# Kernel tuning notes

Hardware: AMD Instinct MI355X
Metric: run time of the kernel (lower is better)

Reference implementation:

```python
import jax, jax.numpy as jnp
from jax import lax

D_MODEL = 1024
BATCH = 1
SEQ = 16384
DEPTH = 4

CHUNK = 64
MEM_LEN = 256
D_MIX = D_MODEL
HEAD_DIM = 64
SSM_WIDTH = D_MIX // 2
SSM_HEADS = SSM_WIDTH // HEAD_DIM
SSM_GROUPS = 2
SSM_STATE = 128
CONV_WIDTH = 4
CONV_DIM = SSM_WIDTH + 2 * SSM_GROUPS * SSM_STATE
SSM_IN = CONV_DIM + SSM_WIDTH + SSM_HEADS
RWKV_WIDTH = D_MIX // 4
RWKV_HEADS = RWKV_WIDTH // HEAD_DIM
DECAY_LORA = 64
AAA_LORA = 64
RWKV_IN = 4 * RWKV_WIDTH + DECAY_LORA + AAA_LORA
XATTN_WIDTH = D_MIX - SSM_WIDTH - RWKV_WIDTH
XATTN_HEADS = XATTN_WIDTH // HEAD_DIM
XATTN_IN = 2 * XATTN_WIDTH
IN_WIDTH = SSM_IN + RWKV_IN + XATTN_IN
NORM_EPS = 1e-6
LNX_EPS = 64e-5
L2_EPS = 1e-12


def rmsnorm(x, w):
    xf = x.astype(jnp.float32)
    y = xf * lax.rsqrt(jnp.mean(xf * xf, axis=-1, keepdims=True) + NORM_EPS)
    return (y * w.astype(jnp.float32)).astype(x.dtype)


def causal_dwconv(u, w, b):
    L = u.shape[1]
    up = jnp.pad(u, ((0, 0), (CONV_WIDTH - 1, 0), (0, 0)))
    out = b
    for j in range(CONV_WIDTH):
        out = out + up[:, j:j + L, :] * w[j]
    return out


def ssd_chunked(xs, dt, A, Bg, Cg):
    b, l, h, p = xs.shape
    g, n = Bg.shape[2], Bg.shape[3]
    nc = l // CHUNK
    rep = h // g
    Bh = jnp.repeat(Bg, rep, axis=2).reshape(b, nc, CHUNK, h, n)
    Ch = jnp.repeat(Cg, rep, axis=2).reshape(b, nc, CHUNK, h, n)
    xdt = (xs * dt[..., None]).reshape(b, nc, CHUNK, h, p)
    a_cs = jnp.cumsum((dt * A).reshape(b, nc, CHUNK, h), axis=2)
    seg = a_cs[:, :, :, None, :] - a_cs[:, :, None, :, :]
    causal = jnp.tril(jnp.ones((CHUNK, CHUNK), dtype=bool))[None, None, :, :, None]
    decay_qs = jnp.exp(jnp.where(causal, seg, -jnp.inf))
    scores = jnp.einsum('bcqhn,bcshn->bcqsh', Ch, Bh) * decay_qs
    y_diag = jnp.einsum('bcqsh,bcshp->bcqhp', scores, xdt)
    decay_to_end = jnp.exp(a_cs[:, :, -1:, :] - a_cs)
    states = jnp.einsum('bcqhn,bcqhp->bchpn', Bh * decay_to_end[..., None], xdt)
    chunk_decay = jnp.exp(a_cs[:, :, -1, :])

    def step(carry, inp):
        st, dec = inp
        return carry * dec[:, :, None, None] + st, carry

    init = jnp.zeros((b, h, p, n), jnp.float32)
    _, prev = lax.scan(step, init, (jnp.moveaxis(states, 1, 0), jnp.moveaxis(chunk_decay, 1, 0)))
    prev = jnp.moveaxis(prev, 0, 1)
    y_off = jnp.einsum('bcqhn,bchpn->bcqhp', Ch * jnp.exp(a_cs)[..., None], prev)
    return (y_diag + y_off).reshape(b, l, h, p)


def mamba2_group(u, conv_w, conv_b, dt_bias, a_log, d_skip, norm_w):
    b, l, _ = u.shape
    xbc = jax.nn.silu(causal_dwconv(u[..., :CONV_DIM], conv_w, conv_b)).astype(jnp.float32)
    z = u[..., CONV_DIM:CONV_DIM + SSM_WIDTH].astype(jnp.float32)
    dt_raw = u[..., CONV_DIM + SSM_WIDTH:].astype(jnp.float32)
    xs = xbc[..., :SSM_WIDTH].reshape(b, l, SSM_HEADS, HEAD_DIM)
    Bg = xbc[..., SSM_WIDTH:SSM_WIDTH + SSM_GROUPS * SSM_STATE].reshape(b, l, SSM_GROUPS, SSM_STATE)
    Cg = xbc[..., SSM_WIDTH + SSM_GROUPS * SSM_STATE:].reshape(b, l, SSM_GROUPS, SSM_STATE)
    dt = jax.nn.softplus(dt_raw + dt_bias.astype(jnp.float32))
    A = -jnp.exp(a_log.astype(jnp.float32))
    y = ssd_chunked(xs, dt, A, Bg, Cg) + d_skip.astype(jnp.float32)[:, None] * xs
    y = y.reshape(b, l, SSM_WIDTH) * jax.nn.silu(z)
    yg = y.reshape(b, l, SSM_GROUPS, SSM_WIDTH // SSM_GROUPS)
    yg = yg * lax.rsqrt(jnp.mean(yg * yg, axis=-1, keepdims=True) + NORM_EPS)
    y = yg.reshape(b, l, SSM_WIDTH) * norm_w.astype(jnp.float32)
    return y.astype(u.dtype)


def rwkv7_recurrence(r, w, k, v, a_vec, b_vec):
    b, l, h, d = r.shape

    def step(S, inp):
        r_t, w_t, k_t, v_t, a_t, b_t = inp
        sa = jnp.einsum('bhij,bhj->bhi', S, a_t)
        S = S * w_t[:, :, None, :] + sa[..., None] * b_t[:, :, None, :] + v_t[..., None] * k_t[:, :, None, :]
        return S, jnp.einsum('bhij,bhj->bhi', S, r_t)

    S0 = jnp.zeros((b, h, d, d), jnp.float32)
    xs = (jnp.moveaxis(r, 1, 0), jnp.moveaxis(w, 1, 0), jnp.moveaxis(k, 1, 0),
          jnp.moveaxis(v, 1, 0), jnp.moveaxis(a_vec, 1, 0), jnp.moveaxis(b_vec, 1, 0))
    _, ys = lax.scan(step, S0, xs)
    return jnp.moveaxis(ys, 0, 1)


def rwkv7_group(u, mu, w0, w2, a0, a2, k_k, k_a, r_k, lnx_w, lnx_b):
    b, l, _ = u.shape
    prev = jnp.pad(u, ((0, 0), (1, 0), (0, 0)))[:, :l, :]
    us = (u + (prev - u) * mu).astype(jnp.float32)
    W = RWKV_WIDTH
    r, k, v, g = us[..., :W], us[..., W:2 * W], us[..., 2 * W:3 * W], us[..., 3 * W:4 * W]
    w_lat = us[..., 4 * W:4 * W + DECAY_LORA]
    a_lat = us[..., 4 * W + DECAY_LORA:]
    w_log = -jax.nn.softplus(-(w0.astype(jnp.float32) + jnp.tanh(w_lat) @ w2.astype(jnp.float32))) - 0.5
    decay = jnp.exp(-jnp.exp(w_log))
    a = jax.nn.sigmoid(a0.astype(jnp.float32) + a_lat @ a2.astype(jnp.float32))
    kk = (k * k_k.astype(jnp.float32)).reshape(b, l, RWKV_HEADS, HEAD_DIM)
    kk = kk / jnp.maximum(jnp.sqrt(jnp.sum(kk * kk, axis=-1, keepdims=True)), L2_EPS)
    k = k * (1.0 + (a - 1.0) * k_a.astype(jnp.float32))
    hs = lambda t: t.reshape(b, l, RWKV_HEADS, HEAD_DIM)
    rh, kh, vh, ah = hs(r), hs(k), hs(v), hs(a)
    y = rwkv7_recurrence(rh, hs(decay), kh, vh, -kk, kk * ah)
    mean = jnp.mean(y, axis=-1, keepdims=True)
    var = jnp.mean(jnp.square(y - mean), axis=-1, keepdims=True)
    y = (y - mean) * lax.rsqrt(var + LNX_EPS)
    y = y * lnx_w.astype(jnp.float32).reshape(RWKV_HEADS, HEAD_DIM) \
        + lnx_b.astype(jnp.float32).reshape(RWKV_HEADS, HEAD_DIM)
    bonus = jnp.sum(rh * kh * r_k.astype(jnp.float32), axis=-1, keepdims=True) * vh
    y = (y + bonus).reshape(b, l, W) * jax.nn.silu(g)
    return y.astype(u.dtype)


def memory_xattn_group(u, mem_k, mem_v):
    b, l, _ = u.shape
    q = u[..., :XATTN_WIDTH].reshape(b, l, XATTN_HEADS, HEAD_DIM)
    g = u[..., XATTN_WIDTH:]
    s = jnp.einsum('blhd,bmhd->bhlm', q.astype(jnp.float32), mem_k.astype(jnp.float32)) * (HEAD_DIM ** -0.5)
    p = jax.nn.softmax(s, axis=-1)
    o = jnp.einsum('bhlm,bmhd->blhd', p, mem_v.astype(jnp.float32)).reshape(b, l, XATTN_WIDTH)
    return (o * jax.nn.silu(g.astype(jnp.float32))).astype(u.dtype)


def setup_inputs(seed: int = 0) -> dict:
    key = jax.random.key(seed)
    ks = jax.random.split(key, 24)
    f32 = jnp.float32
    nrm = lambda k, shape, scale: jax.random.normal(k, shape, f32) * scale
    dt = jnp.exp(jax.random.uniform(ks[8], (DEPTH, SSM_HEADS), f32)
                 * (jnp.log(0.1) - jnp.log(0.001)) + jnp.log(0.001))
    return {
        "x": nrm(ks[0], (BATCH, SEQ, D_MODEL), 1.0),
        "mem": nrm(ks[1], (BATCH, MEM_LEN, D_MODEL), 1.0),
        "mem_norm_w": 1.0 + nrm(ks[2], (D_MODEL,), 0.02),
        "w_mem_kv": nrm(ks[3], (D_MODEL, 2 * XATTN_WIDTH), D_MODEL ** -0.5),
        "pre_norm_w": 1.0 + nrm(ks[4], (DEPTH, D_MODEL), 0.02),
        "w_in": nrm(ks[5], (DEPTH, D_MODEL, IN_WIDTH), D_MODEL ** -0.5),
        "conv_w": nrm(ks[6], (DEPTH, CONV_WIDTH, CONV_DIM), 0.5),
        "conv_b": nrm(ks[7], (DEPTH, CONV_DIM), 0.02),
        "dt_bias": dt + jnp.log(-jnp.expm1(-dt)),
        "a_log": jnp.log(jax.random.uniform(ks[9], (DEPTH, SSM_HEADS), f32, 1.0, 16.0)),
        "d_skip": 1.0 + nrm(ks[10], (DEPTH, SSM_HEADS), 0.1),
        "ssm_norm_w": 1.0 + nrm(ks[11], (DEPTH, SSM_WIDTH), 0.02),
        "shift_mu": jax.random.uniform(ks[12], (DEPTH, RWKV_IN), f32),
        "w0": jax.random.uniform(ks[13], (DEPTH, RWKV_WIDTH), f32, -4.0, 1.0),
        "w2": nrm(ks[14], (DEPTH, DECAY_LORA, RWKV_WIDTH), 0.1),
        "a0": nrm(ks[15], (DEPTH, RWKV_WIDTH), 0.1),
        "a2": nrm(ks[16], (DEPTH, AAA_LORA, RWKV_WIDTH), 0.3 * AAA_LORA ** -0.5),
        "k_k": 0.85 + nrm(ks[17], (DEPTH, RWKV_WIDTH), 0.02),
        "k_a": 1.0 + nrm(ks[18], (DEPTH, RWKV_WIDTH), 0.02),
        "r_k": nrm(ks[19], (DEPTH, RWKV_HEADS, HEAD_DIM), 0.1),
        "lnx_w": 1.0 + nrm(ks[20], (DEPTH, RWKV_WIDTH), 0.02),
        "lnx_b": nrm(ks[21], (DEPTH, RWKV_WIDTH), 0.02),
        "w_out": nrm(ks[22], (DEPTH, D_MIX, D_MODEL), D_MIX ** -0.5),
        "post_norm_w": 1.0 + nrm(ks[23], (DEPTH, D_MODEL), 0.02),
    }


def reference(x, mem, mem_norm_w, w_mem_kv, pre_norm_w, w_in, conv_w, conv_b, dt_bias, a_log,
              d_skip, ssm_norm_w, shift_mu, w0, w2, a0, a2, k_k, k_a, r_k, lnx_w, lnx_b,
              w_out, post_norm_w):
    b = mem.shape[0]
    kv = rmsnorm(mem, mem_norm_w) @ w_mem_kv
    mem_k = kv[..., :XATTN_WIDTH].reshape(b, MEM_LEN, XATTN_HEADS, HEAD_DIM)
    mem_v = kv[..., XATTN_WIDTH:].reshape(b, MEM_LEN, XATTN_HEADS, HEAD_DIM)
    for i in range(DEPTH):
        h = rmsnorm(x, pre_norm_w[i])
        u = h @ w_in[i]
        y_ssm = mamba2_group(u[..., :SSM_IN], conv_w[i], conv_b[i], dt_bias[i], a_log[i],
                             d_skip[i], ssm_norm_w[i])
        y_rwkv = rwkv7_group(u[..., SSM_IN:SSM_IN + RWKV_IN], shift_mu[i], w0[i], w2[i], a0[i],
                             a2[i], k_k[i], k_a[i], r_k[i], lnx_w[i], lnx_b[i])
        y_mem = memory_xattn_group(u[..., SSM_IN + RWKV_IN:], mem_k, mem_v)
        y = jnp.concatenate([y_ssm, y_rwkv, y_mem], axis=-1)
        x = x + rmsnorm(y @ w_out[i], post_norm_w[i])
    return x
```

## Files before the change

### kernel.hip

```cpp
#include <hip/hip_runtime.h>
#include <cstdio>
#include <cstdint>

__device__ __forceinline__ int otid() { int t = threadIdx.x; asm volatile("" : "+v"(t)); return t; }
namespace pg8 {
#define PG8_LAS __attribute__((address_space(3)))
typedef unsigned short bf16_t;
typedef short bf16x8 __attribute__((ext_vector_type(8)));
typedef float f32x4 __attribute__((ext_vector_type(4)));
typedef unsigned u32x4 __attribute__((ext_vector_type(4)));
constexpr int BM = 256, BK = 64, HALF = 128, HTB = HALF * BK * 2  , STAGE_BYTES = 8 * HTB, NXCD = 8, WGM = 8;

__host__ __device__ __forceinline__ int lds_byte(int r, int c) { const int st = (r >> 4) * 2 + (c >> 5), rr = r & 15, cc = c & 31, ob = rr * 64 + cc * 2; return st * 1024 + (ob ^ (((ob >> 9) & 1) << 5)); }
__host__ __device__ __forceinline__ void stage_rc(int b, int& R, int& C) { const int st = b / 1024, sb = b % 1024, swz = sb ^ (((sb >> 9) & 1) << 5); R = (st >> 1) * 16 + swz / 64; C = (st & 1) * 32 + (swz % 64) / 2; }
__host__ __device__ __forceinline__ int perm32(int rho) { const int n = rho >> 4, i = rho & 15; return 8 * (i >> 2) + 4 * n + (i & 3); }

struct Unit { int pm, pn; };
struct Gemm { const bf16_t* A; const bf16_t* Bt; int M, N, K; };

struct StaticOrder {
    int nM, nN, nwg, G, c;
    __host__ __device__ void init(int M, int N, int G_, int c_) { nM = M / BM; nN = N / BM; nwg = nM * nN; G = G_; c = c_; }
    __host__ __device__ bool next(int i, Unit& u) const {
        const long L = (long)i * G + c; if (L >= nwg) return false;
// ... 544 lines not shown
    float L0 = 0.f, L1 = 0.f, Dt = 1.f;
#pragma unroll
    for (int k = 0; k < 32; ++k) { const float d = cdS[seg * 32 + k]; L0 = L0 * d + bf2f(v[k] & 0xffffu); L1 = L1 * d + bf2f(v[k] >> 16); Dt *= d; }
    segL[seg * 128 + pi * 2] = L0; segL[seg * 128 + pi * 2 + 1] = L1; if (pi == 0) segD[seg] = Dt;
    BAR_LDS();
    float c0 = 0.f, c1 = 0.f;
    for (int s2 = 0; s2 < seg; ++s2) { const float d = segD[s2]; c0 = c0 * d + segL[s2 * 128 + pi * 2]; c1 = c1 * d + segL[s2 * 128 + pi * 2 + 1]; }
#pragma unroll
    for (int k = 0; k < 32; ++k) { const float d = cdS[seg * 32 + k]; const unsigned o = f2bf(c0) | (f2bf(c1) << 16);
        c0 = c0 * d + bf2f(v[k] & 0xffffu); c1 = c1 * d + bf2f(v[k] >> 16);
        *(unsigned*)(ST + (size_t)(seg * 32 + k) * 65536 + e0) = o; }
    BAR_LDS();
}
constexpr int S3_LDS = 3072 + (2 * 64 * 136 + 4 * 64 * 72 + 8 * 32 * 72) * 2;
__device__ __forceinline__ void stage_ssd_s3(const Params& P, int l, LAS unsigned char* lds, int first, int stride, int end) {
    const int tid = otid(), lane = tid & 63, wave = tid >> 6, quad = lane >> 4, l15 = lane & 15;
    LAS float* dtS = (LAS float*)lds; LAS float* acS = dtS + 256; LAS float* red = acS + 256;
    LAS bf16* Cn = (LAS bf16*)(lds + 3072); LAS bf16* Bn = Cn + 64 * 136; LAS bf16* XT = Bn + 64 * 136; LAS bf16* SCw = XT + 4 * 64 * 72 + wave * 32 * 72;
    const bf16* U = (const bf16*)(P.ws + WS_U); bf16* Y = (bf16*)(P.ws + WS_H);
    const int hh = wave >> 1, qh = wave & 1;
    const int tseg = tid & 7, cg = tid >> 3; const int kind = cg < 32 ? 0 : (cg < 48 ? 1 : 2);
    const int j0 = kind == 0 ? cg * 8 : (kind == 1 ? (cg - 32) * 8 : (cg - 48) * 8);
#define S3_COL(it) (kind == 0 ? C_XS + ((it) & 1) * 256 + j0 : (kind == 1 ? C_B + ((it) & 1) * 128 + j0 : C_C + ((it) & 1) * 128 + j0))
#define S3_RAW(it) (tid < 256 ? bf2f(U[(size_t)(((it) >> 1) * 64 + (tid & 63)) * NU + C_DT + ((it) & 1) * 4 + (tid >> 6)]) : 0.f)
    bf16x8 rows[11]; float raw = S3_RAW(first);
    conv_issue(U, (first >> 1) * 64 + tseg * 8, S3_COL(first), rows);
    LAS float* cwS = (LAS float*)(lds + S3_LDS);
    conv_weights(PBP(P, PB_CONVW) + (size_t)l * 4 * 1024, PBP(P, PB_CONVB) + l * 1024, S3_COL(first), cwS, tid);
    LAS float* nwS = cwS + 2560; if (tid < 256) nwS[tid] = PBP(P, PB_SSMNW)[l * 512 + (first & 1) * 256 + tid];
    BAR_LDS();
    const int hq = l * 8 + (first & 1) * 4 + ((tid >> 6) & 3); const float dtb = PBP(P, PB_DTB)[hq], Aneg = -__expf(PBP(P, PB_ALOG)[hq]);
    const float dsk = PBP(P, PB_DSKIP)[l * 8 + (first & 1) * 4 + hh];
    for (int item = first; item < end; item += stride) {
    const int c = item >> 1, g = item & 1, t0 = c * 64, h = g * 4 + hh;
    u32x2 zz[2][4];
#pragma unroll
    for (int qb = 0; qb < 2; ++qb)
#pragma unroll
        for (int pb = 0; pb < 4; ++pb) zz[qb][pb] = *(const u32x2*)(U + (size_t)(t0 + qh * 32 + qb * 16 + l15) * NU + C_Z + h * 64 + pb * 16 + quad * 4);
    {   float o[8][8];
        conv_math(rows, t0 + tseg * 8, cwS, cg, o);
        ssd_dt(dtb, Aneg, raw, dtS, acS, tid);
        {   const int nx = item + stride < end ? item + stride : item;
            raw = S3_RAW(nx); conv_issue(U, (nx >> 1) * 64 + tseg * 8, S3_COL(nx), rows); }
        BAR_LDS();
        if (kind == 0) { const int hh2 = j0 >> 6, p0 = j0 & 63;
#pragma unroll
            for (int k = 0; k < 8; ++k) { float v[8];
#pragma unroll
                for (int tok = 0; tok < 8; ++tok) v[tok] = o[tok][k] * dtS[hh2 * 64 + tseg * 8 + tok];
                *(LAS bf16x8*)(XT + (hh2 * 64 + p0 + k) * 72 + tseg * 8) = pack8(v); }
        } else { LAS bf16* dst = (kind == 1 ? Bn : Cn) + (tseg * 8) * 136 + j0;
#pragma unroll
            for (int tok = 0; tok < 8; ++tok) *(LAS bf16x8*)(dst + tok * 136) = pack8(o[tok]); }
    }
    const bf16* ST = (const bf16*)(P.ws + WS_ST) + ((size_t)(c * 8 + h) * 64) * 128;
    bf16x8 pf[4][4];
#pragma unroll
    for (int pb = 0; pb < 4; ++pb)
#pragma unroll
        for (int ks = 0; ks < 4; ++ks) pf[pb][ks] = *(const bf16x8*)(ST + (size_t)(pb * 16 + l15) * 128 + ks * 32 + quad * 8);
    BAR_LDS();
#pragma unroll
    for (int qb = 0; qb < 2; ++qb)
#pragma unroll
        for (int sb = 0; sb < 4; ++sb) { f32x4 acc = (f32x4){0.f, 0.f, 0.f, 0.f};
// ... 127 lines not shown
        float oA[8], oR[8], oK[8], oB[8];
#pragma unroll
        for (int jj = 0; jj < 8; ++jj) { float base = 0.f, LC = 0.f;
#pragma unroll
            for (int w2 = 0; w2 < 8; ++w2) { const float tv = tot[w2 * 64 + ch0 + jj]; base += w2 < wave ? tv : 0.f; LC += tv; }
            const float L = Lc[jj] + base; const float kk = kkn[jj] * inv, b = kk * aS[jj];
            const float eL = __expf(L), eiL = __expf(-L), eh = __expf(LC - L);
            oA[jj] = -kk * __expf(L - lw[jj]); oR[jj] = rr[jj] * eL; oK[jj] = k2[jj] * eiL; oB[jj] = b * eiL;
            VT[(ch0 + jj) * 72 + t] = (bf16)f2bf(vv[jj]); KhT[(ch0 + jj) * 72 + t] = (bf16)f2bf(k2[jj] * eh); BhT[(ch0 + jj) * 72 + t] = (bf16)f2bf(b * eh);
            if (t == 63) wCs[ch0 + jj] = __expf(LC); }
        *(LAS bf16x8*)(At + t * 72 + ch0) = pack8(oA); *(LAS bf16x8*)(Rt + t * 72 + ch0) = pack8(oR); *(LAS bf16x8*)(Kt + t * 72 + ch0) = pack8(oK); *(LAS bf16x8*)(Bt + t * 72 + ch0) = pack8(oB);
    }
    BAR_LDS();
    {   const int mat = wave >> 1, half = wave & 1;
        const LAS bf16* Am = mat < 2 ? At : Rt; const LAS bf16* Bm = (mat == 0 || mat == 3) ? Bt : Kt;
        LAS bf16* Ob = mat == 1 ? Mak : (mat == 2 ? Mrk : Mrb);
#pragma unroll
        for (int tbi = 0; tbi < 2; ++tbi)
#pragma unroll
            for (int sb = 0; sb < 4; ++sb) { const int tb = half * 2 + tbi; f32x4 acc = (f32x4){0.f, 0.f, 0.f, 0.f};
                if (sb <= tb) {
#pragma unroll
                    for (int ks = 0; ks < 2; ++ks) acc = MFMA16(ld_frag(Am, 72, tb * 16, ks * 32, lane), ld_frag(Bm, 72, sb * 16, ks * 32, lane), acc); }
#pragma unroll
                for (int r = 0; r < 4; ++r) { const int t = tb * 16 + quad * 4 + r, s_ = sb * 16 + l15;
                    const bool keep = mat < 2 ? (s_ < t) : (s_ <= t); const float val = keep ? acc[r] : 0.f;
                    if (mat == 0) { Mab[t * 68 + s_] = val; Moff[t * 72 + s_] = (bf16)(sb < tb ? f2bf(val) : 0u); } else Ob[t * 72 + s_] = (bf16)f2bf(val); } }
    }
    BAR_LDS();
    if (wave == 0) {
        for (int e = lane; e < 320; e += 64) *(LAS u32x4v*)(Tb + e * 8) = (u32x4v){0u, 0u, 0u, 0u};
        const int b = quad, cc = l15;
        unsigned ma = (unsigned)(uintptr_t)(Mab + (16 * b) * 68 + 16 * b); asm volatile("" : "+v"(ma)); const LAS float* Mv = (const LAS float*)(uintptr_t)ma;
        float x[16];
#pragma unroll
        for (int t = 0; t < 16; ++t) { float a = t == cc ? 1.f : 0.f;
#pragma unroll
            for (int s_ = 0; s_ < t; ++s_) a += Mv[t * 68 + s_] * x[s_];
            asm volatile("" : "+v"(a) :: "memory");
            x[t] = a; }
#pragma unroll
        for (int t = 0; t < 16; ++t) Tb[(b * 16 + t) * 40 + cc] = (bf16)f2bf(x[t]);
    } else {
        for (int tile = wave - 1; tile < 16; tile += 7) { const int tb = tile >> 2, ib = tile & 3; f32x4 acc = (f32x4){0.f, 0.f, 0.f, 0.f};
#pragma unroll
            for (int ks = 0; ks < 2; ++ks) acc = MFMA16(ld_frag(Mak, 72, tb * 16, ks * 32, lane), ld_frag(VT, 72, ib * 16, ks * 32, lane), acc);
#pragma unroll
            for (int r = 0; r < 4; ++r) RHS2[(tb * 16 + quad * 4 + r) * 68 + ib * 16 + l15] = acc[r]; }
    }
    BAR_LDS();
    {   LAS bf16* XTw = (wave < 4 ? X1T : X2T) + (wave & 3) * 16 * 72; LAS bf16* Rp = (LAS bf16*)(lds + RW_RPT) + wave * 512;
        for (int e = lane; e < 144; e += 64) *(LAS u32x4v*)(XTw + e * 8) = (u32x4v){0u, 0u, 0u, 0u};
        *(LAS u32x4v*)(Rp + lane * 8) = (u32x4v){0u, 0u, 0u, 0u};
#pragma unroll
        for (int b = 0; b < 4; ++b) {
            f32x4 acc;
#pragma unroll
            for (int r = 0; r < 4; ++r) { const int t = 16 * b + quad * 4 + r; acc[r] = wave < 4 ? bf2f(At[t * 72 + wave * 16 + l15]) : RHS2[t * 68 + (wave - 4) * 16 + l15]; }
            asm volatile("s_waitcnt lgkmcnt(0)" ::: "memory");
            if (b >= 1) acc = MFMA16(ld_frag(Moff, 72, 16 * b, 0, lane), ld_frag(XTw, 72, 0, 0, lane), acc);
            if (b == 3) acc = MFMA16(ld_frag(Moff, 72, 48, 32, lane), ld_frag(XTw, 72, 0, 32, lane), acc);
            *(LAS u32x2*)(Rp + l15 * 32 + quad * 4) = pack4(acc[0], acc[1], acc[2], acc[3]);
            asm volatile("s_waitcnt lgkmcnt(0)" ::: "memory");
            const f32x4 xb = MFMA16(ld_frag(Tb + b * 640, 40, 0, 0, lane), ld_frag(Rp, 32, 0, 0, lane), ((f32x4){0.f, 0.f, 0.f, 0.f}));
            *(LAS u32x2*)(XTw + l15 * 72 + 16 * b + quad * 4) = pack4(xb[0], xb[1], xb[2], xb[3]);
            asm volatile("s_waitcnt lgkmcnt(0)" ::: "memory");
        }
    }
    BAR_LDS();
    {   const int mat = wave >> 1, half = wave & 1;
        bf16* Q1g = (bf16*)(P.ws + WS_Q1) + (size_t)pi * 4096; bf16* Y0g = (bf16*)(P.ws + WS_Y0) + (size_t)pi * 4096;
        bf16* PcTg = (bf16*)(P.ws + WS_PCT) + (size_t)pi * 4096; bf16* Gcg = (bf16*)(P.ws + WS_GC) + (size_t)pi * 4096;
// ... 82 lines not shown
    for (int s0 = 0; s0 < nsteps; s0 += 8) {
        u32x4v pt[8], gf[8][2];
#pragma unroll
        for (int s_ = 0; s_ < 8; ++s_) { const int sg = s0 + s_;
            pt[s_] = (u32x4v){0u, 0u, 0u, 0u}; gf[s_][0] = pt[s_]; gf[s_][1] = pt[s_];
            if (sg < nsteps) {
                const bool grp = sg < gI; const size_t idx = grp ? (size_t)(sg * 4 + h) : (size_t)((gI * 16 + sg - gI) * 4 + h);
                const bf16* ptp = (const bf16*)(P.ws + (grp ? WS_PGT : WS_PCT)) + idx * 4096; const bf16* gp = (const bf16*)(P.ws + (grp ? WS_GG : WS_GC)) + idx * 4096 + (rb * 64 + lane) * 16;
                pt[s_] = *(const u32x4v*)(ptp + tid * 8);
                if (wave < 4) { gf[s_][0] = *(const u32x4v*)gp; gf[s_][1] = *(const u32x4v*)(gp + 8); } } }
        BAR_LDS();
#pragma unroll
        for (int s_ = 0; s_ < 8; ++s_) *(LAS u32x4v*)(PTs + s_ * 4608 + (tid >> 3) * 72 + (tid & 7) * 8) = pt[s_];
        BAR_LDS();
        if (wave < 4) {
#pragma unroll
            for (int s_ = 0; s_ < 8; ++s_) { const int sg = s0 + s_;
                if (sg < nsteps) {
                    if (sg >= gI) {
                        const int quad = lane >> 4, l15 = lane & 15;
#pragma unroll
                        for (int jb = 0; jb < 4; ++jb) *(LAS u32x2*)(Sb + l15 * 72 + jb * 16 + quad * 4) = pack4(acc[jb][0], acc[jb][1], acc[jb][2], acc[jb][3]);
                        asm volatile("s_waitcnt lgkmcnt(0)" ::: "memory");
                        bf16* S0g = (bf16*)(P.ws + WS_S0) + (size_t)((gI * 16 + sg - gI) * 4 + h) * 4096 + (rb * 16 + (lane >> 2)) * 64 + (lane & 3) * 16;
                        const LAS bf16* sp = Sb + (lane >> 2) * 72 + (lane & 3) * 16;
                        *(u32x4v*)S0g = *(const LAS u32x4v*)sp; *(u32x4v*)(S0g + 8) = *(const LAS u32x4v*)(sp + 8);
                        asm volatile("s_waitcnt lgkmcnt(0)" ::: "memory"); }
                    chain_step(acc, PTs + s_ * 4608, Sb, gf[s_], true, lane); } }
        }
    }
    BAR_LDS();
}

__device__ __forceinline__ void stage_rwkv_y(const Params& P, int l, int wt, int lane) {
    const int pi = wt >> 2, tb = wt & 3, c = pi >> 2, h = pi & 3, quad = lane >> 4, l15 = lane & 15;
    const bf16* S0g = (const bf16*)(P.ws + WS_S0) + (size_t)pi * 4096; const bf16* Q1g = (const bf16*)(P.ws + WS_Q1) + (size_t)pi * 4096; const bf16* Y0g = (const bf16*)(P.ws + WS_Y0) + (size_t)pi * 4096;
    const bf16* U = (const bf16*)(P.ws + WS_U); bf16* Y = (bf16*)(P.ws + WS_H);
    const int tl = tb * 16 + l15, tg = c * 64 + tl;
    const bf16* qp = Q1g + tl * 64 + quad * 8;
    const bf16x8 q0 = *(const bf16x8*)qp, q1 = *(const bf16x8*)(qp + 32);
    f32x4 y[4];
    u32x2 vc[4], vp[4], gc[4], gp[4];
    const bf16* uc = U + (size_t)tg * NU + h * 64 + quad * 4;
#pragma unroll
    for (int ib = 0; ib < 4; ++ib) {
        const u32x2 y0 = *(const u32x2*)(Y0g + tl * 64 + ib * 16 + quad * 4);
        y[ib] = (f32x4){bf2f(y0.x & 0xffffu), bf2f(y0.x >> 16), bf2f(y0.y & 0xffffu), bf2f(y0.y >> 16)};
        vc[ib] = *(const u32x2*)(uc + C_V + ib * 16); gc[ib] = *(const u32x2*)(uc + C_G + ib * 16);
        const bf16* up_ = tg > 0 ? uc - NU : uc;
        vp[ib] = *(const u32x2*)(up_ + C_V + ib * 16); gp[ib] = *(const u32x2*)(up_ + C_G + ib * 16);
        if (tg == 0) { vp[ib] = (u32x2){0u, 0u}; gp[ib] = (u32x2){0u, 0u}; } }
    const float bs = ((const float*)(P.ws + WS_BS))[(size_t)tg * 4 + h];
    const float* mu = PBP(P, PB_MU) + (size_t)l * 1152;
    f32x4 muv[4], mug[4], lnw[4], lnb[4];
#pragma unroll
    for (int ib = 0; ib < 4; ++ib) { const int chn = h * 64 + ib * 16 + quad * 4;
        muv[ib] = *(const f32x4*)(mu + 512 + chn); mug[ib] = *(const f32x4*)(mu + 768 + chn); lnw[ib] = *(const f32x4*)(PBP(P, PB_LNW) + l * 256 + chn); lnb[ib] = *(const f32x4*)(PBP(P, PB_LNB) + l * 256 + chn); }
#pragma unroll
    for (int ib = 0; ib < 4; ++ib) { const bf16* sp = S0g + (ib * 16 + l15) * 64 + quad * 8;
        y[ib] = MFMA16(*(const bf16x8*)sp, q0, y[ib]); y[ib] = MFMA16(*(const bf16x8*)(sp + 32), q1, y[ib]); }
    float s = 0.f;
#pragma unroll
    for (int ib = 0; ib < 4; ++ib) s += (y[ib][0] + y[ib][1]) + (y[ib][2] + y[ib][3]);
    s += __shfl_xor(s, 16); s += __shfl_xor(s, 32);
    const float mean = s * (1.f / 64.f);
    float q = 0.f;
#pragma unroll
    for (int ib = 0; ib < 4; ++ib)
#pragma unroll
        for (int r = 0; r < 4; ++r) { const float d = y[ib][r] - mean; q += d * d; }
    q += __shfl_xor(q, 16); q += __shfl_xor(q, 32);
    const float rstd = rsqrtf(q * (1.f / 64.f) + LNX_EPS);
#pragma unroll
    for (int ib = 0; ib < 4; ++ib) { const int chn = h * 64 + ib * 16 + quad * 4;
        float o[4];
#pragma unroll
        for (int r = 0; r < 4; ++r) {
            const unsigned wv = r < 2 ? vc[ib].x : vc[ib].y, wvp = r < 2 ? vp[ib].x : vp[ib].y, wg = r < 2 ? gc[ib].x : gc[ib].y, wgp = r < 2 ? gp[ib].x : gp[ib].y;
            const float cv = bf2f((r & 1) ? (wv >> 16) : (wv & 0xffffu)), pv = bf2f((r & 1) ? (wvp >> 16) : (wvp & 0xffffu));
            const float cg = bf2f((r & 1) ? (wg >> 16) : (wg & 0xffffu)), pg = bf2f((r & 1) ? (wgp >> 16) : (wgp & 0xffffu));
            const float v = cv + (pv - cv) * muv[ib][r], g = cg + (pg - cg) * mug[ib][r];
            const float yn = (y[ib][r] - mean) * rstd * lnw[ib][r] + lnb[ib][r];
            o[r] = (yn + bs * v) * silu_f(g); }
        *(u32x2*)(Y + (size_t)tg * D + 512 + chn) = pack4(o[0], o[1], o[2], o[3]); }
}

constexpr int SK_KS = 128, SK_LD = 136, SK_BUF = NSK * SK_LD;
constexpr int SK_LDS = 2 * SK_BUF * 2;
__device__ __forceinline__ void stage_skinny(const Params& P, int l, LAS unsigned char* lds, int blk) {
    const int tid = otid(), lane = tid & 63, wave = tid >> 6, quad = lane >> 4, l15 = lane & 15;
    LAS bf16* Bs = (LAS bf16*)lds;
    const bf16* H = (const bf16*)(P.ws + WS_H) + (size_t)(blk * 64 + (wave & 3) * 16 + l15) * D + quad * 8;
    const bf16* W = (const bf16*)(P.ws + WS_WIN) + ((size_t)l * NU + NMAIN) * D;
    const int ct0 = (wave >> 2) * 5, nct = (wave >> 2) ? 4 : 5;
    f32x4 acc[5];
#pragma unroll
    for (int i = 0; i < 5; ++i) acc[i] = (f32x4){0.f, 0.f, 0.f, 0.f};
    u32x4v bp[5]; bf16x8 af[4];
#define SK_LOAD(s_) do { _Pragma("unroll") for (int i = 0; i < 5; ++i) { const int e = tid + i * 512; const int e2 = e < 2304 ? e : 2303; bp[i] = *(const u32x4v*)(W + (size_t)(e2 >> 4) * D + (s_) * SK_KS + (e2 & 15) * 8); } \
        _Pragma("unroll") for (int ks = 0; ks < 4; ++ks) af[ks] = *(const bf16x8*)(H + (s_) * SK_KS + ks * 32); } while (0)
#define SK_STORE(b_) do { _Pragma("unroll") for (int i = 0; i < 5; ++i) { const int e = tid + i * 512; if (e < 2304) *(LAS u32x4v*)(Bs + (b_) * SK_BUF + (e >> 4) * SK_LD + (e & 15) * 8) = bp[i]; } } while (0)
    SK_LOAD(0);
    SK_STORE(0);
    bf16x8 ac[4];
#pragma unroll
    for (int ks = 0; ks < 4; ++ks) ac[ks] = af[ks];
    BAR_LDS();
    for (int s_ = 0; s_ < 8; ++s_) {
        const int sn = s_ + 1 < 8 ? s_ + 1 : 7;
        SK_LOAD(sn);
        const LAS bf16* Bb = Bs + (s_ & 1) * SK_BUF;
#pragma unroll
        for (int i = 0; i < 5; ++i) if (i < nct) {
#pragma unroll
            for (int ks = 0; ks < 4; ++ks) acc[i] = MFMA16(ld_frag(Bb, SK_LD, (ct0 + i) * 16, ks * 32, lane), ac[ks], acc[i]); }
        BAR_LDS();
        SK_STORE((s_ + 1) & 1);
// ... 1 lines not shown
        for (int ks = 0; ks < 4; ++ks) ac[ks] = af[ks];
        BAR_LDS();
    }
    bf16* Uo = (bf16*)(P.ws + WS_U) + (size_t)(blk * 64 + (wave & 3) * 16 + l15) * NU + NMAIN + quad * 4;
#pragma unroll
    for (int i = 0; i < 5; ++i) if (i < nct) *(u32x2*)(Uo + (ct0 + i) * 16) = pack4(acc[i][0], acc[i][1], acc[i][2], acc[i][3]);
#undef SK_LOAD
#undef SK_STORE
}

constexpr int NT = 512;
constexpr int DUP_SUB = -1;
constexpr int REP_XA = 1, REP_S1 = 1, REP_P1 = 1, REP_OUT = 1, REP_SS3 = 1, REP_CMP = 1, REP_Y = 1;
constexpr int LDS_BYTES = 147456, MISC_OFF = LDS_BYTES - 256;
constexpr int CW_BAR = 4096;
static_assert(XA_LDS <= MISC_OFF && S3_LDS + 11264 <= MISC_OFF && S1_LDS + 10240 <= MISC_OFF && RW_END <= MISC_OFF && CH_END <= MISC_OFF && SK_LDS <= MISC_OFF && pg8::STAGE_BYTES <= MISC_OFF, "LDS map");

__global__ void __launch_bounds__(NT, 2) mega_fwd(Params P) {
    extern __shared__ __attribute__((aligned(16))) unsigned char lds_raw[];
    LAS unsigned char* lds_base = (LAS unsigned char*)lds_raw;
    volatile LAS unsigned* MISC = (volatile LAS unsigned*)(lds_base + MISC_OFF);
    const int tid = otid(), wave = __builtin_amdgcn_readfirstlane(tid >> 6), G = gridDim.x, bx = blockIdx.x;
    if (tid < 64) MISC[tid] = 0u;
    __syncthreads();
    XcdBarrier bar = xcd_barrier_post((unsigned*)(P.ws + WS_CTL) + CW_BAR, MISC + 8);
    {
        LAS unsigned char* lds = lds_base; const int gw = bx * 8 + wave, NGW = G * 8;
        stage_blob(P, bx * NT + tid, G * NT);
        for (int it = bx; it < N_PREP_ITEMS; it += G) stage_prep_weights(P, lds, it);
        for (int m = bx; m < MEM_LEN; m += G) stage_memkv(P, lds, m);
        for (int m = gw; m < M; m += NGW) prenorm_row(P.x + (size_t)m * D, P.pre_norm_w, (bf16*)(P.ws + WS_H) + (size_t)m * D, tid & 63);
        xcd_barrier(bar);
    }
    constexpr int PER = 7 + (DUP_SUB >= 0 ? 1 : 0), NPH = 1 + DEPTH * PER;
#pragma unroll 1
    for (int ph = 1; ph < NPH; ++ph) {
        Params Q;
        {   uintptr_t w_ = (uintptr_t)P.ws, o_ = (uintptr_t)P.out, x_ = (uintptr_t)P.x;
            asm volatile("" : "+s"(w_), "+s"(o_), "+s"(x_));
            Q.ws = (unsigned char*)(GAS unsigned char*)w_; Q.out = (float*)(GAS float*)o_; Q.x = (const float*)(GAS const float*)x_; }
        unsigned lds_a = (unsigned)(uintptr_t)lds_base; asm volatile("" : "+s"(lds_a)); LAS unsigned char* lds = (LAS unsigned char*)(uintptr_t)lds_a;
        int bx = blockIdx.x, G = gridDim.x; asm volatile("" : "+s"(bx), "+s"(G));
        const int tid = otid(), wave = __builtin_amdgcn_readfirstlane(tid >> 6), gw = bx * 8 + wave, NGW = G * 8;
        const int l = (ph - 1) / PER, s_ = (ph - 1) % PER, sub = (DUP_SUB >= 0 && s_ > DUP_SUB) ? s_ - 1 : s_;
        if (sub == 0) {
            pg8::Gemm g{(const bf16*)(Q.ws + WS_H), (const bf16*)(Q.ws + WS_WIN) + (size_t)l * NU * D, M, NMAIN, D};
            pg8::StaticOrder S; S.init(M, NMAIN, G, bx);
            pg8::EpiBf16 E{(bf16*)(Q.ws + WS_U), NU};
            pg8::gemm_phase<pg8::EpiBf16, pg8::StaticOrder, true, true>(lds, g, S, E);
            for (int it = bx; it < M / 64; it += G) stage_skinny(Q, l, lds, it);
        } else if (sub == 1) {
            for (int r_ = 0; r_ < REP_XA; ++r_) for (int it = bx; it < (M / 256) * 4; it += G) stage_xattn(Q, lds, it);
            for (int r_ = 0; r_ < REP_S1; ++r_) stage_ssd_s1(Q, l, lds, bx, G, NCHUNK * 2);
            for (int r_ = 0; r_ < REP_P1; ++r_) stage_rwkv_p1(Q, l, lds, bx, G, NCHUNK * 4);
        } else if (sub == 2) {
            if (bx < 64) for (int r_ = 0; r_ < REP_CMP; ++r_) stage_rwkv_compose(Q, lds, bx);
            else for (int it = bx - 64; it < 512; it += G - 64) stage_ssd_scan(Q, lds, it);
        } else if (sub == 3) {
            if (bx < 64) for (int r_ = 0; r_ < REP_OUT; ++r_) stage_rwkv_chain(Q, lds, bx);
            else for (int r_ = 0; r_ < REP_SS3; ++r_) stage_ssd_s3(Q, l, lds, bx - 64, G - 64, NCHUNK * 2);
        } else if (sub == 4) {
            for (int r_ = 0; r_ < REP_Y; ++r_) for (int wt = gw; wt < NCHUNK * 4 * 4; wt += NGW) stage_rwkv_y(Q, l, wt, tid & 63);
        } else if (sub == 5) {
            pg8::Gemm g{(const bf16*)(Q.ws + WS_H), (const bf16*)(Q.ws + WS_WOUT) + (size_t)l * D * D, M, D, D};
            pg8::StaticOrder S; S.init(M, D, G, bx);
            pg8::EpiBf16 E{(bf16*)(Q.ws + WS_U), D};
            pg8::gemm_phase<pg8::EpiBf16, pg8::StaticOrder, true, true>(lds, g, S, E);
        } else {
            const float* xin = l == 0 ? Q.x : Q.out;
            for (int m = gw; m < M; m += NGW)
                post_row((const bf16*)(Q.ws + WS_U) + (size_t)m * D, xin + (size_t)m * D, PBP(Q, PB_POSTNW) + l * D, Q.out + (size_t)m * D,
                         l + 1 < DEPTH ? PBP(Q, PB_PRENW) + (l + 1) * D : nullptr, l + 1 < DEPTH ? (bf16*)(Q.ws + WS_H) + (size_t)m * D : nullptr, tid & 63);
        }
        if (ph + 1 < NPH) { XcdBarrier b2 = bar; asm volatile("" : "+s"(b2.x), "+s"(b2.bar)); xcd_barrier(b2); }
    }
}

extern "C" void kernel_launch(void* const* d_in, const int* in_sizes, int n_in, void* d_out, int out_size, void* d_ws, size_t ws_size, hipStream_t stream) {
    static int grid = 0;
    if (grid == 0) {
        if (n_in != 24 || in_sizes[0] != M * D || out_size != M * D || ws_size < WS_END) { fprintf(stderr, "kernel_launch: unexpected shapes n_in %d in0 %d out %d ws %zu\n", n_in, n_in > 0 ? in_sizes[0] : -1, out_size, ws_size); grid = -1; return; }
        int dev = 0, cus = 0, per_cu = 0;
        if (hipGetDevice(&dev) != hipSuccess || hipDeviceGetAttribute(&cus, hipDeviceAttributeMultiprocessorCount, dev) != hipSuccess) { grid = -1; return; }
        if (hipFuncSetAttribute((const void*)mega_fwd, hipFuncAttributeMaxDynamicSharedMemorySize, LDS_BYTES) != hipSuccess) { fprintf(stderr, "kernel_launch: hipFuncSetAttribute failed\n"); grid = -1; return; }
        if (hipOccupancyMaxActiveBlocksPerMultiprocessor(&per_cu, (const void*)mega_fwd, NT, LDS_BYTES) != hipSuccess || per_cu < 1) fprintf(stderr, "kernel_launch: occupancy query says %d\n", per_cu);
        (void)hipGetLastError();
        grid = cus;
    }
    if (grid < 0) return;
    if (hipMemsetAsync((char*)d_ws + WS_CTL, 0, 1 * MiB, stream) != hipSuccess) return;
    Params P{};
    const float** pp = (const float**)&P;
    for (int i = 0; i < 24; ++i) pp[i] = (const float*)d_in[i];
    P.out = (float*)d_out; P.ws = (unsigned char*)d_ws;
    hipLaunchKernelGGL(mega_fwd, dim3(grid), dim3(NT), LDS_BYTES, stream, P);
}
// ... 1 lines not shown
```

Baseline: 1.692 ms.

## Fold RWKV output stage into chain phase with pipelined LDS-staged loads

Removes the separate RWKV y phase, cutting one grid-wide barrier per layer, and runs the y computation on the 64 blocks that just finished the RWKV chain. The y work is restructured as a software-pipelined sequence where each wave handles two (chunk, head) pairs of four 16-token tiles, with coalesced loads staged through LDS and parameters cached in LDS. It also preloads the triangular matrix row into registers in the compose solve and rematerialises thread indices in the SSD s3 loop. The risk is that the y work now runs only on 64 blocks, which may serialise behind the chain instead of spreading across the whole grid.

```diff
diff --git a/kernel.hip b/kernel.hip
--- a/kernel.hip
+++ b/kernel.hip
@@ -600,6 +600,9 @@
     const int hq = l * 8 + (first & 1) * 4 + ((tid >> 6) & 3); const float dtb = PBP(P, PB_DTB)[hq], Aneg = -__expf(PBP(P, PB_ALOG)[hq]);
     const float dsk = PBP(P, PB_DSKIP)[l * 8 + (first & 1) * 4 + hh];
     for (int item = first; item < end; item += stride) {
+    const int tid = otid(), lane = tid & 63, wave = tid >> 6, quad = lane >> 4, l15 = lane & 15, hh = wave >> 1, qh = wave & 1;
+    const int tseg = tid & 7, cg = tid >> 3; const int kind = cg < 32 ? 0 : (cg < 48 ? 1 : 2); const int j0 = kind == 0 ? cg * 8 : (kind == 1 ? (cg - 32) * 8 : (cg - 48) * 8);
+    LAS bf16* SCw = XT + 4 * 64 * 72 + wave * 32 * 72;
     const int c = item >> 1, g = item & 1, t0 = c * 64, h = g * 4 + hh;
     u32x2 zz[2][4];
 #pragma unroll
@@ -793,12 +796,15 @@
         for (int e = lane; e < 320; e += 64) *(LAS u32x4v*)(Tb + e * 8) = (u32x4v){0u, 0u, 0u, 0u};
         const int b = quad, cc = l15;
         unsigned ma = (unsigned)(uintptr_t)(Mab + (16 * b) * 68 + 16 * b); asm volatile("" : "+v"(ma)); const LAS float* Mv = (const LAS float*)(uintptr_t)ma;
-        float x[16];
+        float x[16], mrow[16][16];
+#pragma unroll
+        for (int t = 1; t < 16; ++t)
+#pragma unroll
+            for (int s_ = 0; s_ < t; ++s_) mrow[t][s_] = Mv[t * 68 + s_];
 #pragma unroll
         for (int t = 0; t < 16; ++t) { float a = t == cc ? 1.f : 0.f;
 #pragma unroll
-            for (int s_ = 0; s_ < t; ++s_) a += Mv[t * 68 + s_] * x[s_];
-            asm volatile("" : "+v"(a) :: "memory");
+            for (int s_ = 0; s_ < t; ++s_) a += mrow[t][s_] * x[s_];
             x[t] = a; }
 #pragma unroll
         for (int t = 0; t < 16; ++t) Tb[(b * 16 + t) * 40 + cc] = (bf16)f2bf(x[t]);
@@ -947,38 +953,46 @@
     BAR_LDS();
 }
 
-__device__ __forceinline__ void stage_rwkv_y(const Params& P, int l, int wt, int lane) {
-    const int pi = wt >> 2, tb = wt & 3, c = pi >> 2, h = pi & 3, quad = lane >> 4, l15 = lane & 15;
-    const bf16* S0g = (const bf16*)(P.ws + WS_S0) + (size_t)pi * 4096; const bf16* Q1g = (const bf16*)(P.ws + WS_Q1) + (size_t)pi * 4096; const bf16* Y0g = (const bf16*)(P.ws + WS_Y0) + (size_t)pi * 4096;
-    const bf16* U = (const bf16*)(P.ws + WS_U); bf16* Y = (bf16*)(P.ws + WS_H);
-    const int tl = tb * 16 + l15, tg = c * 64 + tl;
-    const bf16* qp = Q1g + tl * 64 + quad * 8;
-    const bf16x8 q0 = *(const bf16x8*)qp, q1 = *(const bf16x8*)(qp + 32);
+constexpr int YW_LD = 72, YW_Y0 = 0, YW_V = 16 * YW_LD, YW_G = YW_V + 17 * YW_LD, YW_Q = YW_G + 17 * YW_LD, YW_O = YW_Q + 16 * YW_LD, YW_ELEMS = YW_O + 16 * YW_LD, YW_BYTES = YW_ELEMS * 2;
+struct YS { bf16x8 f[4][2]; };
+__device__ __forceinline__ void y_issue_s(const Params& P, int pi, int lane, YS& S) {
+    const int quad = lane >> 4, l15 = lane & 15; const bf16* S0g = (const bf16*)(P.ws + WS_S0) + (size_t)pi * 4096;
+#pragma unroll
+    for (int ib = 0; ib < 4; ++ib) { const bf16* sp = S0g + (ib * 16 + l15) * 64 + quad * 8; S.f[ib][0] = *(const bf16x8*)sp; S.f[ib][1] = *(const bf16x8*)(sp + 32); }
+}
+struct YL { u32x4v y0[2], q[2], v[3], g[3]; float bs; };
+__device__ __forceinline__ void y_issue(const Params& P, int pi, int tb, int lane, YL& T) {
+    const int c = pi >> 2, h = pi & 3, r8 = lane >> 3, c8 = (lane & 7) * 8, t0 = c * 64 + tb * 16;
+    const bf16* Q1g = (const bf16*)(P.ws + WS_Q1) + (size_t)pi * 4096 + (tb * 16) * 64; const bf16* Y0g = (const bf16*)(P.ws + WS_Y0) + (size_t)pi * 4096 + (tb * 16) * 64;
+    const bf16* U = (const bf16*)(P.ws + WS_U) + h * 64 + c8;
+#pragma unroll
+    for (int k = 0; k < 2; ++k) { T.y0[k] = *(const u32x4v*)(Y0g + (k * 8 + r8) * 64 + c8); T.q[k] = *(const u32x4v*)(Q1g + (k * 8 + r8) * 64 + c8); }
+#pragma unroll
+    for (int k = 0; k < 3; ++k) { int tr = t0 - 1 + k * 8 + r8; tr = tr < 0 ? 0 : (tr > t0 + 15 ? t0 + 15 : tr);
+        T.v[k] = *(const u32x4v*)(U + (size_t)tr * NU + C_V); T.g[k] = *(const u32x4v*)(U + (size_t)tr * NU + C_G); }
+    T.bs = ((const float*)(P.ws + WS_BS))[(size_t)(t0 + (lane & 15)) * 4 + h];
+}
+__device__ __forceinline__ void y_compute(const Params& P, const LAS float* ycs, LAS bf16* ysw, const YS& S, int pi, int tb, int lane, const YL& T) {
+    const int c = pi >> 2, h = pi & 3, quad = lane >> 4, l15 = lane & 15, r8 = lane >> 3, c8 = (lane & 7) * 8, t0 = c * 64 + tb * 16;
+    bf16* Y = (bf16*)(P.ws + WS_H);
+#pragma unroll
+    for (int k = 0; k < 2; ++k) { *(LAS u32x4v*)(ysw + YW_Y0 + (k * 8 + r8) * YW_LD + c8) = T.y0[k]; *(LAS u32x4v*)(ysw + YW_Q + (k * 8 + r8) * YW_LD + c8) = T.q[k]; }
+#pragma unroll
+    for (int k = 0; k < 3; ++k) { const int rr = k * 8 + r8; if (rr < 17) { u32x4v vv = T.v[k], gg = T.g[k];
+            if (t0 == 0 && rr == 0) { vv = (u32x4v){0u, 0u, 0u, 0u}; gg = vv; }
+            *(LAS u32x4v*)(ysw + YW_V + rr * YW_LD + c8) = vv; *(LAS u32x4v*)(ysw + YW_G + rr * YW_LD + c8) = gg; } }
+    asm volatile("s_waitcnt lgkmcnt(0)" ::: "memory");
+    const bf16x8 q0 = ld_frag(ysw + YW_Q, YW_LD, 0, 0, lane), q1 = ld_frag(ysw + YW_Q, YW_LD, 0, 32, lane);
     f32x4 y[4];
-    u32x2 vc[4], vp[4], gc[4], gp[4];
-    const bf16* uc = U + (size_t)tg * NU + h * 64 + quad * 4;
-#pragma unroll
-    for (int ib = 0; ib < 4; ++ib) {
-        const u32x2 y0 = *(const u32x2*)(Y0g + tl * 64 + ib * 16 + quad * 4);
-        y[ib] = (f32x4){bf2f(y0.x & 0xffffu), bf2f(y0.x >> 16), bf2f(y0.y & 0xffffu), bf2f(y0.y >> 16)};
-        vc[ib] = *(const u32x2*)(uc + C_V + ib * 16); gc[ib] = *(const u32x2*)(uc + C_G + ib * 16);
-        const bf16* up_ = tg > 0 ? uc - NU : uc;
-        vp[ib] = *(const u32x2*)(up_ + C_V + ib * 16); gp[ib] = *(const u32x2*)(up_ + C_G + ib * 16);
-        if (tg == 0) { vp[ib] = (u32x2){0u, 0u}; gp[ib] = (u32x2){0u, 0u}; } }
-    const float bs = ((const float*)(P.ws + WS_BS))[(size_t)tg * 4 + h];
-    const float* mu = PBP(P, PB_MU) + (size_t)l * 1152;
-    f32x4 muv[4], mug[4], lnw[4], lnb[4];
-#pragma unroll
-    for (int ib = 0; ib < 4; ++ib) { const int chn = h * 64 + ib * 16 + quad * 4;
-        muv[ib] = *(const f32x4*)(mu + 512 + chn); mug[ib] = *(const f32x4*)(mu + 768 + chn); lnw[ib] = *(const f32x4*)(PBP(P, PB_LNW) + l * 256 + chn); lnb[ib] = *(const f32x4*)(PBP(P, PB_LNB) + l * 256 + chn); }
-#pragma unroll
-    for (int ib = 0; ib < 4; ++ib) { const bf16* sp = S0g + (ib * 16 + l15) * 64 + quad * 8;
-        y[ib] = MFMA16(*(const bf16x8*)sp, q0, y[ib]); y[ib] = MFMA16(*(const bf16x8*)(sp + 32), q1, y[ib]); }
-    float s = 0.f;
-#pragma unroll
-    for (int ib = 0; ib < 4; ++ib) s += (y[ib][0] + y[ib][1]) + (y[ib][2] + y[ib][3]);
-    s += __shfl_xor(s, 16); s += __shfl_xor(s, 32);
-    const float mean = s * (1.f / 64.f);
+#pragma unroll
+    for (int ib = 0; ib < 4; ++ib) { const u32x2 t = *(const LAS u32x2*)(ysw + YW_Y0 + l15 * YW_LD + ib * 16 + quad * 4);
+        y[ib] = (f32x4){bf2f(t.x & 0xffffu), bf2f(t.x >> 16), bf2f(t.y & 0xffffu), bf2f(t.y >> 16)};
+        y[ib] = MFMA16(S.f[ib][0], q0, y[ib]); y[ib] = MFMA16(S.f[ib][1], q1, y[ib]); }
+    float s_ = 0.f;
+#pragma unroll
+    for (int ib = 0; ib < 4; ++ib) s_ += (y[ib][0] + y[ib][1]) + (y[ib][2] + y[ib][3]);
+    s_ += __shfl_xor(s_, 16); s_ += __shfl_xor(s_, 32);
+    const float mean = s_ * (1.f / 64.f);
     float q = 0.f;
 #pragma unroll
     for (int ib = 0; ib < 4; ++ib)
@@ -986,18 +1000,40 @@
         for (int r = 0; r < 4; ++r) { const float d = y[ib][r] - mean; q += d * d; }
     q += __shfl_xor(q, 16); q += __shfl_xor(q, 32);
     const float rstd = rsqrtf(q * (1.f / 64.f) + LNX_EPS);
-#pragma unroll
-    for (int ib = 0; ib < 4; ++ib) { const int chn = h * 64 + ib * 16 + quad * 4;
+    const float bs = __shfl(T.bs, l15);
+#pragma unroll
+    for (int ib = 0; ib < 4; ++ib) { const int cl = ib * 16 + quad * 4;
+        const f32x4 muv = *(const LAS f32x4*)(ycs + cl), mug = *(const LAS f32x4*)(ycs + 64 + cl), lnw = *(const LAS f32x4*)(ycs + 128 + cl), lnb = *(const LAS f32x4*)(ycs + 192 + cl);
+        const u32x2 vc = *(const LAS u32x2*)(ysw + YW_V + (l15 + 1) * YW_LD + cl), vp = *(const LAS u32x2*)(ysw + YW_V + l15 * YW_LD + cl);
+        const u32x2 gc = *(const LAS u32x2*)(ysw + YW_G + (l15 + 1) * YW_LD + cl), gp = *(const LAS u32x2*)(ysw + YW_G + l15 * YW_LD + cl);
         float o[4];
 #pragma unroll
         for (int r = 0; r < 4; ++r) {
-            const unsigned wv = r < 2 ? vc[ib].x : vc[ib].y, wvp = r < 2 ? vp[ib].x : vp[ib].y, wg = r < 2 ? gc[ib].x : gc[ib].y, wgp = r < 2 ? gp[ib].x : gp[ib].y;
+            const unsigned wv = r < 2 ? vc.x : vc.y, wvp = r < 2 ? vp.x : vp.y, wg = r < 2 ? gc.x : gc.y, wgp = r < 2 ? gp.x : gp.y;
             const float cv = bf2f((r & 1) ? (wv >> 16) : (wv & 0xffffu)), pv = bf2f((r & 1) ? (wvp >> 16) : (wvp & 0xffffu));
             const float cg = bf2f((r & 1) ? (wg >> 16) : (wg & 0xffffu)), pg = bf2f((r & 1) ? (wgp >> 16) : (wgp & 0xffffu));
-            const float v = cv + (pv - cv) * muv[ib][r], g = cg + (pg - cg) * mug[ib][r];
-            const float yn = (y[ib][r] - mean) * rstd * lnw[ib][r] + lnb[ib][r];
+            const float v = cv + (pv - cv) * muv[r], g = cg + (pg - cg) * mug[r];
+            const float yn = (y[ib][r] - mean) * rstd * lnw[r] + lnb[r];
             o[r] = (yn + bs * v) * silu_f(g); }
-        *(u32x2*)(Y + (size_t)tg * D + 512 + chn) = pack4(o[0], o[1], o[2], o[3]); }
+        *(LAS u32x2*)(ysw + YW_O + l15 * YW_LD + cl) = pack4(o[0], o[1], o[2], o[3]); }
+    asm volatile("s_waitcnt lgkmcnt(0)" ::: "memory");
+#pragma unroll
+    for (int k = 0; k < 2; ++k) *(u32x4v*)(Y + (size_t)(t0 + k * 8 + r8) * D + 512 + h * 64 + c8) = *(const LAS u32x4v*)(ysw + YW_O + (k * 8 + r8) * YW_LD + c8);
+    asm volatile("s_waitcnt lgkmcnt(0)" ::: "memory");
+}
+__device__ __forceinline__ void stage_rwkv_y(const Params& P, const LAS float* ycs, LAS bf16* ysw, int pa, int pb, int lane) {
+    YS Sa, Sb; YL A, B;
+#define YSB __builtin_amdgcn_sched_barrier(0)
+    y_issue_s(P, pa, lane, Sa); y_issue(P, pa, 0, lane, A); YSB;
+    y_issue(P, pa, 1, lane, B); YSB; y_compute(P, ycs, ysw, Sa, pa, 0, lane, A); YSB;
+    y_issue(P, pa, 2, lane, A); YSB; y_compute(P, ycs, ysw, Sa, pa, 1, lane, B); YSB;
+    y_issue(P, pa, 3, lane, B); y_issue_s(P, pb, lane, Sb); YSB; y_compute(P, ycs, ysw, Sa, pa, 2, lane, A); YSB;
+    y_issue(P, pb, 0, lane, A); YSB; y_compute(P, ycs, ysw, Sa, pa, 3, lane, B); YSB;
+    y_issue(P, pb, 1, lane, B); YSB; y_compute(P, ycs, ysw, Sb, pb, 0, lane, A); YSB;
+    y_issue(P, pb, 2, lane, A); YSB; y_compute(P, ycs, ysw, Sb, pb, 1, lane, B); YSB;
+    y_issue(P, pb, 3, lane, B); YSB; y_compute(P, ycs, ysw, Sb, pb, 2, lane, A); YSB;
+    y_compute(P, ycs, ysw, Sb, pb, 3, lane, B);
+#undef YSB
 }
 
 constexpr int SK_KS = 128, SK_LD = 136, SK_BUF = NSK * SK_LD;
@@ -1065,7 +1101,7 @@
         for (int m = gw; m < M; m += NGW) prenorm_row(P.x + (size_t)m * D, P.pre_norm_w, (bf16*)(P.ws + WS_H) + (size_t)m * D, tid & 63);
         xcd_barrier(bar);
     }
-    constexpr int PER = 7 + (DUP_SUB >= 0 ? 1 : 0), NPH = 1 + DEPTH * PER;
+    constexpr int PER = 6 + (DUP_SUB >= 0 ? 1 : 0), NPH = 1 + DEPTH * PER;
 #pragma unroll 1
     for (int ph = 1; ph < NPH; ++ph) {
         Params Q;
@@ -1090,11 +1126,15 @@
             if (bx < 64) for (int r_ = 0; r_ < REP_CMP; ++r_) stage_rwkv_compose(Q, lds, bx);
             else for (int it = bx - 64; it < 512; it += G - 64) stage_ssd_scan(Q, lds, it);
         } else if (sub == 3) {
-            if (bx < 64) for (int r_ = 0; r_ < REP_OUT; ++r_) stage_rwkv_chain(Q, lds, bx);
+            if (bx < 64) { for (int r_ = 0; r_ < REP_OUT; ++r_) stage_rwkv_chain(Q, lds, bx);
+                {   LAS float* ycs = (LAS float*)lds; const int hy = bx & 3;
+                    if (tid < 256) { const int a_ = tid >> 6, ch = hy * 64 + (tid & 63);
+                        const int off = a_ == 0 ? PB_MU + l * 1152 + 512 + ch : (a_ == 1 ? PB_MU + l * 1152 + 768 + ch : (a_ == 2 ? PB_LNW + l * 256 + ch : PB_LNB + l * 256 + ch));
+                        ycs[tid] = PBP(Q, 0)[off]; }
+                    asm volatile("s_waitcnt vmcnt(0)" ::: "memory"); __syncthreads();
+                    for (int r_ = 0; r_ < REP_Y; ++r_) stage_rwkv_y(Q, ycs, (LAS bf16*)(lds + 1024 + wave * YW_BYTES), ((bx >> 2) * 16 + wave) * 4 + hy, ((bx >> 2) * 16 + wave + 8) * 4 + hy, tid & 63); } }
             else for (int r_ = 0; r_ < REP_SS3; ++r_) stage_ssd_s3(Q, l, lds, bx - 64, G - 64, NCHUNK * 2);
         } else if (sub == 4) {
-            for (int r_ = 0; r_ < REP_Y; ++r_) for (int wt = gw; wt < NCHUNK * 4 * 4; wt += NGW) stage_rwkv_y(Q, l, wt, tid & 63);
-        } else if (sub == 5) {
             pg8::Gemm g{(const bf16*)(Q.ws + WS_H), (const bf16*)(Q.ws + WS_WOUT) + (size_t)l * D * D, M, D, D};
             pg8::StaticOrder S; S.init(M, D, G, bx);
             pg8::EpiBf16 E{(bf16*)(Q.ws + WS_U), D};
```

Result: faster. 1.593 ms (-5.9%).
